# Kernel optimization log

Measured on AMD Instinct MI355X. Metric: run time of the kernel, lower is better.

## Reference

```python
"""Hybrid decoder trunk (2 layers), Hymba-style parallel head groups.

Each layer: RMSNorm -> one combined input projection whose columns are split among
three token mixers running in parallel on the same normalised input:
  A) chunked causal gMLP spatial gating (4 groups x 128 ch, chunks of 128 positions)
  B) differential attention with rotary positions (4 heads, q/k 2x128, v 256)
  C) short gated depthwise causal conv mixer (4 channel groups x 128 ch, width 3)
Each group output is RMS-normalised per head/group, concatenated (2048 wide), scaled by a
learned gain and sent through one output projection; residual add; RMSNorm -> SwiGLU FFN;
residual add. A final RMSNorm ends the trunk.

Inputs: x (BATCH, SEQ, D_MODEL) f32, positions (BATCH, SEQ) int32, per-layer parameters
stacked on a leading DEPTH axis. Output: (BATCH, SEQ, D_MODEL).
"""
import math
import jax, jax.numpy as jnp
from jax import lax

D_MODEL = 2048
BATCH = 8
SEQ = 4096
DEPTH = 2

HEAD_DIM = 128
UNIT = D_MODEL // (4 * HEAD_DIM)
GMLP_GROUPS = UNIT
GMLP_CHUNK = 128
GMLP_WIDTH = GMLP_GROUPS * HEAD_DIM
DIFF_HEADS = UNIT
DIFF_QK_WIDTH = DIFF_HEADS * 2 * HEAD_DIM
DIFF_V_DIM = 2 * HEAD_DIM
DIFF_WIDTH = DIFF_HEADS * DIFF_V_DIM
DIFF_Q_BLOCK = 128
CONV_GROUPS = UNIT
CONV_WIDTH = CONV_GROUPS * HEAD_DIM
CONV_K = 3
MIX_WIDTH = GMLP_WIDTH + DIFF_WIDTH + CONV_WIDTH
IN_PROJ_WIDTH = 2 * GMLP_WIDTH + 2 * DIFF_QK_WIDTH + DIFF_WIDTH + 3 * CONV_WIDTH
SPLIT_IDX = [2 * GMLP_WIDTH,
             2 * GMLP_WIDTH + DIFF_QK_WIDTH,
             2 * GMLP_WIDTH + 2 * DIFF_QK_WIDTH,
             2 * GMLP_WIDTH + 2 * DIFF_QK_WIDTH + DIFF_WIDTH]
D_FF = ((8 * D_MODEL + 3 * 256 - 1) // (3 * 256)) * 256
ROPE_THETA = 10000.0
RMS_EPS = 1e-6
LN_EPS = 1e-5


def rms_norm(x, g):
    xf = x.astype(jnp.float32)
    y = xf * lax.rsqrt(jnp.mean(xf * xf, axis=-1, keepdims=True) + RMS_EPS)
    return (y * g.astype(jnp.float32)).astype(x.dtype)


def group_rms(x):
    xf = x.astype(jnp.float32)
    return (xf * lax.rsqrt(jnp.mean(xf * xf, axis=-1, keepdims=True) + RMS_EPS)).astype(x.dtype)


def rope(x, cos, sin):
    xf = x.astype(jnp.float32)
    x1, x2 = jnp.split(xf, 2, axis=-1)
    out = jnp.concatenate([x1 * cos - x2 * sin, x2 * cos + x1 * sin], axis=-1)
    return out.astype(x.dtype)


def gmlp_mixer(z, ln_g, ln_b, ws, bs):
    b_, s_, _ = z.shape
    z = jax.nn.gelu(z, approximate=False).reshape(b_, s_, 2, GMLP_GROUPS, HEAD_DIM)
    u, v = z[:, :, 0], z[:, :, 1]
    vf = v.astype(jnp.float32)
    mu = jnp.mean(vf, axis=-1, keepdims=True)
    var = jnp.mean(jnp.square(vf - mu), axis=-1, keepdims=True)
    vn = ((vf - mu) * lax.rsqrt(var + LN_EPS) * ln_g.astype(jnp.float32)
          + ln_b.astype(jnp.float32)).astype(v.dtype)
    vn = vn.reshape(b_, s_ // GMLP_CHUNK, GMLP_CHUNK, GMLP_GROUPS, HEAD_DIM)
    causal = jnp.tril(jnp.ones((GMLP_CHUNK, GMLP_CHUNK), dtype=bool))
    w = jnp.where(causal[None], ws, jnp.zeros_like(ws))
    mixed = jnp.einsum('gts,bnsgc->bntgc', w, vn) + jnp.transpose(bs)[:, :, None]
    return u * mixed.reshape(b_, s_, GMLP_GROUPS, HEAD_DIM)


def diff_attention(q, k, v, lam, cos, sin):
    b_, s_, h_, _, d_ = q.shape
    nb = s_ // DIFF_Q_BLOCK
    q = rope(q, cos, sin) * (1.0 / math.sqrt(d_))
    k = rope(k, cos, sin)
    qb = q.reshape(b_, nb, DIFF_Q_BLOCK, h_, 2, d_).transpose(1, 0, 3, 4, 2, 5)
    kt = k.transpose(0, 2, 3, 1, 4)
    vt = v.transpose(0, 2, 1, 3)
    key_pos = jnp.arange(s_)

    def block(args):
        q_blk, i = args
        s = jnp.einsum('bhmqd,bhmkd->bhmqk', q_blk, kt).astype(jnp.float32)
        q_pos = i * DIFF_Q_BLOCK + jnp.arange(DIFF_Q_BLOCK)
        causal = key_pos[None, :] <= q_pos[:, None]
        s = jnp.where(causal, s, -jnp.inf)
        p = jax.nn.softmax(s, axis=-1)
        a = p[:, :, 0] - lam * p[:, :, 1]
        return jnp.einsum('bhqk,bhkd->bhqd', a.astype(vt.dtype), vt)

    o = lax.map(block, (qb, jnp.arange(nb)))
    return o.transpose(1, 0, 3, 2, 4).reshape(b_, s_, h_, 2 * d_)


def short_conv_mixer(bg, cg, hc, conv_w):
    xh = cg * hc
    y = lax.conv_general_dilated(
        xh, conv_w[:, None, :].astype(xh.dtype), window_strides=(1,),
        padding=[(CONV_K - 1, 0)], dimension_numbers=('NWC', 'WIO', 'NWC'),
        feature_group_count=CONV_WIDTH)
    return bg * y


def setup_inputs(seed: int = 0) -> dict:
    key = jax.random.key(seed)
    ks = jax.random.split(key, 20)
    f32 = jnp.float32
    nrm = lambda k, shape, scale: jax.random.normal(k, shape, f32) * scale
    return {
        "x": nrm(ks[0], (BATCH, SEQ, D_MODEL), 1.0),
        "positions": jnp.broadcast_to(jnp.arange(SEQ, dtype=jnp.int32), (BATCH, SEQ)),
        "attn_norm": 1.0 + nrm(ks[1], (DEPTH, D_MODEL), 0.02),
        "w_in": nrm(ks[2], (DEPTH, D_MODEL, IN_PROJ_WIDTH), D_MODEL ** -0.5),
        "gmlp_ln_g": 1.0 + nrm(ks[3], (DEPTH, GMLP_GROUPS, HEAD_DIM), 0.02),
        "gmlp_ln_b": nrm(ks[4], (DEPTH, GMLP_GROUPS, HEAD_DIM), 0.02),
        "gmlp_ws": nrm(ks[5], (DEPTH, GMLP_GROUPS, GMLP_CHUNK, GMLP_CHUNK), GMLP_CHUNK ** -0.5),
        "gmlp_bs": 1.0 + nrm(ks[6], (DEPTH, GMLP_GROUPS, GMLP_CHUNK), 0.02),
        "lambda_q1": nrm(ks[7], (DEPTH, HEAD_DIM), 0.1),
        "lambda_k1": nrm(ks[8], (DEPTH, HEAD_DIM), 0.1),
        "lambda_q2": nrm(ks[9], (DEPTH, HEAD_DIM), 0.1),
        "lambda_k2": nrm(ks[10], (DEPTH, HEAD_DIM), 0.1),
        "conv_w": nrm(ks[11], (DEPTH, CONV_K, CONV_WIDTH), CONV_K ** -0.5),
        "mix_norm": 1.0 + nrm(ks[12], (DEPTH, MIX_WIDTH), 0.02),
        "w_out": nrm(ks[13], (DEPTH, MIX_WIDTH, D_MODEL), MIX_WIDTH ** -0.5),
        "ffn_norm": 1.0 + nrm(ks[14], (DEPTH, D_MODEL), 0.02),
        "w_gate": nrm(ks[15], (DEPTH, D_MODEL, D_FF), D_MODEL ** -0.5),
        "w_up": nrm(ks[16], (DEPTH, D_MODEL, D_FF), D_MODEL ** -0.5),
        "w_down": nrm(ks[17], (DEPTH, D_FF, D_MODEL), D_FF ** -0.5),
        "final_norm": 1.0 + nrm(ks[18], (D_MODEL,), 0.02),
    }


def reference(x, positions, attn_norm, w_in, gmlp_ln_g, gmlp_ln_b, gmlp_ws, gmlp_bs,
              lambda_q1, lambda_k1, lambda_q2, lambda_k2, conv_w, mix_norm, w_out,
              ffn_norm, w_gate, w_up, w_down, final_norm):
    b_, s_, _ = x.shape
    inv_freq = 1.0 / (ROPE_THETA ** (jnp.arange(0, HEAD_DIM, 2, dtype=jnp.float32) / HEAD_DIM))
    ang = positions.astype(jnp.float32)[..., None] * inv_freq
    cos = jnp.cos(ang)[:, :, None, None, :]
    sin = jnp.sin(ang)[:, :, None, None, :]

    for l in range(DEPTH):
        h = rms_norm(x, attn_norm[l])
        z = h @ w_in[l]
        za, zq, zk, zv, zc = jnp.split(z, SPLIT_IDX, axis=-1)

        ya = gmlp_mixer(za, gmlp_ln_g[l], gmlp_ln_b[l], gmlp_ws[l], gmlp_bs[l])

        lam_init = 0.8 - 0.6 * math.exp(-0.3 * l)
        lam = (jnp.exp(jnp.sum(lambda_q1[l].astype(jnp.float32) * lambda_k1[l].astype(jnp.float32)))
               - jnp.exp(jnp.sum(lambda_q2[l].astype(jnp.float32) * lambda_k2[l].astype(jnp.float32)))
               + lam_init)
        yb = diff_attention(zq.reshape(b_, s_, DIFF_HEADS, 2, HEAD_DIM),
                            zk.reshape(b_, s_, DIFF_HEADS, 2, HEAD_DIM),
                            zv.reshape(b_, s_, DIFF_HEADS, DIFF_V_DIM), lam, cos, sin)
        yb = group_rms(yb) * (1.0 - lam_init)

        bg, cg, hc = jnp.split(zc, 3, axis=-1)
        yc = short_conv_mixer(bg, cg, hc, conv_w[l]).reshape(b_, s_, CONV_GROUPS, HEAD_DIM)

        mix = jnp.concatenate([group_rms(ya).reshape(b_, s_, GMLP_WIDTH),
                               yb.reshape(b_, s_, DIFF_WIDTH),
                               group_rms(yc).reshape(b_, s_, CONV_WIDTH)], axis=-1)
        mix = mix * mix_norm[l].astype(mix.dtype)
        x = x + mix @ w_out[l]

        h = rms_norm(x, ffn_norm[l])
        x = x + (jax.nn.silu(h @ w_gate[l]) * (h @ w_up[l])) @ w_down[l]

    return rms_norm(x, final_norm)
```

## Files before the change

kernel.hip:

```cpp
#include <hip/hip_runtime.h>
#include <hip/hip_cooperative_groups.h>
#include <hip/hip_bf16.h>
#include <cstdio>
#include <cstdint>
#include <cmath>
namespace cg = cooperative_groups;
template <int X> __device__ __forceinline__ float swz(float v) { return __int_as_float(__builtin_amdgcn_ds_swizzle(__float_as_int(v), 0x1f | (X << 10))); }
__device__ __forceinline__ float sum32(float v) { auto rr = __builtin_amdgcn_permlane32_swap(__float_as_uint(v), __float_as_uint(v), false, false); return __uint_as_float(rr[0]) + __uint_as_float(rr[1]); }
namespace pg8 {
#define PG8_LAS __attribute__((address_space(3)))
typedef unsigned short bf16_t;
typedef short bf16x8 __attribute__((ext_vector_type(8)));
typedef float f32x4 __attribute__((ext_vector_type(4)));
typedef unsigned u32x4 __attribute__((ext_vector_type(4)));
constexpr int BM = 256, BK = 64, HALF = 128, HTB = HALF * BK * 2  , STAGE_BYTES = 8 * HTB, NXCD = 8, WGM = 8;

__host__ __device__ __forceinline__ int lds_byte(int r, int c) { const int st = (r >> 4) * 2 + (c >> 5), rr = r & 15, cc = c & 31, ob = rr * 64 + cc * 2; return st * 1024 + (ob ^ (((ob >> 9) & 1) << 5)); }
__host__ __device__ __forceinline__ void stage_rc(int b, int& R, int& C) { const int st = b / 1024, sb = b % 1024, swz = sb ^ (((sb >> 9) & 1) << 5); R = (st >> 1) * 16 + swz / 64; C = (st & 1) * 32 + (swz % 64) / 2; }
__host__ __device__ __forceinline__ int perm32(int rho) { const int n = rho >> 4, i = rho & 15; return 8 * (i >> 2) + 4 * n + (i & 3); }

struct Unit { int pm, pn; };
struct Gemm { const bf16_t* A; const bf16_t* Bt; int M, N, K; };

struct StaticOrder {
// ... 28 lines not shown
                for (int bj = 0; bj < 2; ++bj) { const f32x4 v0 = acc[ai][bj][m][0] * rs, v1 = acc[ai][bj][m][1] * rs;
                    u32x4 w; w.x = cvt_pk_bf16(v0[0], v0[1]); w.y = cvt_pk_bf16(v0[2], v0[3]); w.z = cvt_pk_bf16(v1[0], v1[1]); w.w = cvt_pk_bf16(v1[2], v1[3]);
                    *(u32x4*)(rowp + bj * HALF) = w; } }
    }
};
struct EpiIn {
    static constexpr bool PERM = true, AFTER_DRAIN = false, HAS_INIT = false;
    bf16_t* Z; int ldc; RsTab T; bf16_t* QK; bf16_t* V; const float* ctab; const float* stab;
    __device__ __forceinline__ void operator()(const f32x4 (&acc)[2][2][4][2], const Unit& u, int wr, int wc, int fr, int fq) const {
        const int row0 = u.pm * BM + wr * 64 + fr, pn = u.pn;
        if (pn < 4 || pn >= 16) {
            const int col0 = pn * BM + wc * 32 + 8 * fq;
#pragma unroll
            for (int ai = 0; ai < 2; ++ai)
#pragma unroll
                for (int m = 0; m < 4; ++m) { const int row = row0 + ai * HALF + m * 16; const float rs = T.get(u.pm, wr * 64 + fr + ai * HALF + m * 16); bf16_t* rowp = Z + (size_t)row * ldc + col0;
#pragma unroll
                    for (int bj = 0; bj < 2; ++bj) { const f32x4 v0 = acc[ai][bj][m][0] * rs, v1 = acc[ai][bj][m][1] * rs;
                        u32x4 w; w.x = cvt_pk_bf16(v0[0], v0[1]); w.y = cvt_pk_bf16(v0[2], v0[3]); w.z = cvt_pk_bf16(v1[0], v1[1]); w.w = cvt_pk_bf16(v1[2], v1[3]);
                        *(u32x4*)(rowp + bj * HALF) = w; } }
        } else if (pn < 12) {
            const int hd = (pn - 4) * 2 + (wc >> 1), j0 = 32 * (wc & 1) + 8 * fq;
#pragma unroll
            for (int g2 = 0; g2 < 4; ++g2) { const int ai = g2 >> 1, m0 = (g2 & 1) * 2;
                f32x4 tc[2][4];
#pragma unroll
                for (int mm = 0; mm < 2; ++mm) { const size_t tb = (size_t)(row0 + ai * HALF + (m0 + mm) * 16) * 64 + j0;
                    tc[mm][0] = *(const f32x4*)(ctab + tb); tc[mm][1] = *(const f32x4*)(ctab + tb + 4); tc[mm][2] = *(const f32x4*)(stab + tb); tc[mm][3] = *(const f32x4*)(stab + tb + 4); }
#pragma unroll
                for (int mm = 0; mm < 2; ++mm) { const int m = m0 + mm; const int row = row0 + ai * HALF + m * 16; const float rs = T.get(u.pm, wr * 64 + fr + ai * HALF + m * 16);
                    const f32x4 c0 = tc[mm][0], c1 = tc[mm][1], s0 = tc[mm][2], s1 = tc[mm][3];
                    const f32x4 a0 = acc[ai][0][m][0] * rs, a1 = acc[ai][0][m][1] * rs, b0 = acc[ai][1][m][0] * rs, b1 = acc[ai][1][m][1] * rs;
                    const f32x4 p0 = a0 * c0 - b0 * s0, p1 = a1 * c1 - b1 * s1, q0 = b0 * c0 + a0 * s0, q1 = b1 * c1 + a1 * s1;
                    bf16_t* dp = QK + (((size_t)(row >> 12) * 16 + hd) * 4096 + (row & 4095)) * 128 + j0;
                    u32x4 w; w.x = cvt_pk_bf16(p0[0], p0[1]); w.y = cvt_pk_bf16(p0[2], p0[3]); w.z = cvt_pk_bf16(p1[0], p1[1]); w.w = cvt_pk_bf16(p1[2], p1[3]); *(u32x4*)dp = w;
                    w.x = cvt_pk_bf16(q0[0], q0[1]); w.y = cvt_pk_bf16(q0[2], q0[3]); w.z = cvt_pk_bf16(q1[0], q1[1]); w.w = cvt_pk_bf16(q1[2], q1[3]); *(u32x4*)(dp + 64) = w; }
            }
        } else {
#pragma unroll
            for (int ai = 0; ai < 2; ++ai)
#pragma unroll
                for (int m = 0; m < 4; ++m) { const int row = row0 + ai * HALF + m * 16; const float rs = T.get(u.pm, wr * 64 + fr + ai * HALF + m * 16);
#pragma unroll
                    for (int bj = 0; bj < 2; ++bj) { const f32x4 v0 = acc[ai][bj][m][0] * rs, v1 = acc[ai][bj][m][1] * rs;
                        bf16_t* dp = V + (((size_t)(row >> 12) * 8 + (pn - 12) * 2 + bj) * 4096 + (row & 4095)) * 128 + wc * 32 + 8 * fq;
                        u32x4 w; w.x = cvt_pk_bf16(v0[0], v0[1]); w.y = cvt_pk_bf16(v0[2], v0[3]); w.z = cvt_pk_bf16(v1[0], v1[1]); w.w = cvt_pk_bf16(v1[2], v1[3]);
                        *(u32x4*)dp = w; } }
        }
    }
};
__device__ __forceinline__ float swiglu1(float g, float u) { return g * u * __builtin_amdgcn_rcpf(1.0f + __builtin_amdgcn_exp2f(-1.4426950408889634f * g)); }
struct EpiSwiGLU {
    static constexpr bool PERM = true, AFTER_DRAIN = false, HAS_INIT = false;
    bf16_t* O; int ldc; RsTab T;
// ... 433 lines not shown
    if constexpr (F32) {
#pragma unroll
        for (int d0 = 0; d0 < 8; ++d0) S.qr[d0] = pack8(S.tq[2 * d0], S.tq[2 * d0 + 1]); }
    __syncthreads();
#undef RESC
#undef KBASE
#undef ACT
#undef MASKT
#undef SEAM_K0
#undef HALF_STEP
}
#undef ROW
#undef VMW
#undef VMWN
#undef SLOAD_H
#undef SWRITE_HK
#undef SWRITE_HV
#undef SWRITE_H
#undef SLOAD_F
#undef SWRITE_KF
#undef SWRITE_VF

constexpr int P_QB = 128, SHM_VT = 2 * SHM_V;
constexpr int L_K = 0, L_V = 2 * SHM_K, L_P = L_V + 2 * SHM_VT, L_M = L_P + 2 * NW * 2048, L_WS = L_M + 2 * NW * 256, PAIR_LDS_BYTES = L_WS + NW * 256;
__device__ __forceinline__ void pair_core(const bf16* Qp, const bf16* Kp, const bf16* V0p, const bf16* V1p, int P0, char* lds, f32x16 (&o)[4]) {
    int tid_o = threadIdx.x; asm volatile("" : "+v"(tid_o));
    const int tid = tid_o, wid = __builtin_amdgcn_readfirstlane(tid >> 6), lane = tid & 63, r32 = lane & 31, hi = lane >> 5;
    const int wq = wid & 3, half = wid >> 2;
    const int NT = (P0 + P_QB) / KVBLK;
    const int qlo = P0 + wq * QBLK, qm = qlo + r32 - 4 * hi;
    char* K_lds = lds + L_K; char* V_lds = lds + L_V;
    float* ws = (float*)(lds + L_WS) + wid * 64; float* li_l = ws; float* al_l = ws + 32;
    float* Mmine = (float*)(lds + L_M) + wid * 64 + lane; const float* Mpart = (const float*)(lds + L_M) + (wid ^ 4) * 64 + lane;
    u32x4* Pmine = (u32x4*)(lds + L_P + wid * 2048) + lane; const u32x4* Ppart = (const u32x4*)(lds + L_P + (wid ^ 4) * 2048) + lane;
    const int sr = tid >> 4, sc = (tid & 15) * 8, vst0 = v_st(sr, sc), vst1 = v_st(32 + sr, sc), kws = KSWZ(sr, sc * 2);
    const int vb0 = (int)(uintptr_t)V_lds + half * SHM_V + v_rd_base(lane);
    const unsigned sof0 = (unsigned)(sr * D + sc) * 2u;
    bf16x8 qr[8];
#pragma unroll
    for (int d0 = 0; d0 < 8; ++d0) qr[d0] = load8<bf16>(Qp + (size_t)(wq * QBLK + r32) * D + d0 * 16 + hi * 8);
    const char* kb[4];
#pragma unroll
    for (int dd = 0; dd < 4; ++dd) kb[dd] = K_lds + half * (32 * 256) + KSWZ(r32, (dd * 16 + hi * 8) * 2);
    float m_reg = -1e30f, l_reg = 0.f;
#pragma unroll
    for (int d_ = 0; d_ < 4; ++d_) o[d_] = f32x16{};
    bf16x8 st_k0, st_k1, st_v00, st_v01, st_v10, st_v11;
#define PLOAD(k0) do { st_k0 = load8<bf16>(Kp + (size_t)((k0) + sr) * D + sc); st_k1 = load8<bf16>(Kp + (size_t)((k0) + 32 + sr) * D + sc);            \
                       st_v00 = load8<bf16>(V0p + (size_t)((k0) + sr) * D + sc); st_v01 = load8<bf16>(V0p + (size_t)((k0) + 32 + sr) * D + sc);        \
                       st_v10 = load8<bf16>(V1p + (size_t)((k0) + sr) * D + sc); st_v11 = load8<bf16>(V1p + (size_t)((k0) + 32 + sr) * D + sc); } while (0)
#define PWRITE(bf) do { *(bf16x8*)(K_lds + (bf) * SHM_K + kws) = st_k0; *(bf16x8*)(K_lds + (bf) * SHM_K + kws + 32 * 256) = st_k1;                       \
                        *(bf16x8*)(V_lds + (bf) * SHM_VT + vst0) = st_v00; *(bf16x8*)(V_lds + (bf) * SHM_VT + vst1) = st_v01;                             \
                        *(bf16x8*)(V_lds + (bf) * SHM_VT + SHM_V + vst0) = st_v10; *(bf16x8*)(V_lds + (bf) * SHM_VT + SHM_V + vst1) = st_v11; } while (0)
#define PTRRD(dst, base, off) asm volatile("ds_read_b64_tr_b16 %0, %1 offset:%2" : "=&v"(dst) : "v"(base), "i"(off) : "memory")
#define PPV_D0(d0) do { s16x4 l0, l1, l2, l3, h0, h1, h2, h3; constexpr int b_ = v_rd_off(d0, 0, 0);                                                        \
        PTRRD(l0, vbo, b_); PTRRD(h0, vbo, b_ + 2048); PTRRD(l1, vbo, b_ + 4096); PTRRD(h1, vbo, b_ + 6144); PTRRD(l2, vbp, b_); PTRRD(h2, vbp, b_ + 2048); PTRRD(l3, vbp, b_ + 4096); PTRRD(h3, vbp, b_ + 6144); \
        asm volatile("s_waitcnt lgkmcnt(0)" ::: "memory"); SBAR(); __builtin_amdgcn_s_setprio(1);                                                             \
        o[d0] = __builtin_amdgcn_mfma_f32_32x32x16_bf16(own0_, (bf16x8){l0[0], l0[1], l0[2], l0[3], h0[0], h0[1], h0[2], h0[3]}, o[d0], 0, 0, 0);             \
        o[d0] = __builtin_amdgcn_mfma_f32_32x32x16_bf16(own1_, (bf16x8){l1[0], l1[1], l1[2], l1[3], h1[0], h1[1], h1[2], h1[3]}, o[d0], 0, 0, 0);             \
        o[d0] = __builtin_amdgcn_mfma_f32_32x32x16_bf16(pt0, (bf16x8){l2[0], l2[1], l2[2], l2[3], h2[0], h2[1], h2[2], h2[3]}, o[d0], 0, 0, 0);               \
        o[d0] = __builtin_amdgcn_mfma_f32_32x32x16_bf16(pt1, (bf16x8){l3[0], l3[1], l3[2], l3[3], h3[0], h3[1], h3[2], h3[3]}, o[d0], 0, 0, 0); __builtin_amdgcn_s_setprio(0); } while (0)
#define PPV(vbuf, own0, own1) do { const u32x4 q0_ = Ppart[(vbuf) * 1024], q1_ = Ppart[(vbuf) * 1024 + 64];     const bf16x8 pt0 = __builtin_bit_cast(bf16x8, q0_), pt1 = __builtin_bit_cast(bf16x8, q1_), own0_ = own0, own1_ = own1;   \
        const int vbo = vb0 + (vbuf) * SHM_VT + half * 8192, vbp = vb0 + (vbuf) * SHM_VT + (half ^ 1) * 8192; PPV_D0(0); PPV_D0(1); PPV_D0(2); PPV_D0(3); } while (0)
    constexpr float C2 = 1.4426950408889634f * SCALE;
#define PBAR() asm volatile("s_waitcnt lgkmcnt(0)\n\ts_barrier" ::: "memory")
#define PLOADK(k0) do { const char* kt_ = (const char*)Kp + (size_t)(k0) * (D * 2); st_k0 = *(const bf16x8*)(kt_ + sof0); st_k1 = *(const bf16x8*)(kt_ + 32 * D * 2 + sof0); } while (0)
#define PLOADV(k0) do { const char* v0_ = (const char*)V0p + (size_t)(k0) * (D * 2); const char* v1_ = (const char*)V1p + (size_t)(k0) * (D * 2);                          \
                        st_v00 = *(const bf16x8*)(v0_ + sof0); st_v01 = *(const bf16x8*)(v0_ + 32 * D * 2 + sof0); st_v10 = *(const bf16x8*)(v1_ + sof0); st_v11 = *(const bf16x8*)(v1_ + 32 * D * 2 + sof0); } while (0)
#define PWRITEK(bf) do { *(bf16x8*)(K_lds + (bf) * SHM_K + kws) = st_k0; *(bf16x8*)(K_lds + (bf) * SHM_K + kws + 32 * 256) = st_k1; } while (0)
#define PWRITEV(bf) do { *(bf16x8*)(V_lds + (bf) * SHM_VT + vst0) = st_v00; *(bf16x8*)(V_lds + (bf) * SHM_VT + vst1) = st_v01;                            \
                         *(bf16x8*)(V_lds + (bf) * SHM_VT + SHM_V + vst0) = st_v10; *(bf16x8*)(V_lds + (bf) * SHM_VT + SHM_V + vst1) = st_v11; } while (0)
#define PQKT(P, bf) do { P = f32x16{}; bf16x8 kf_[8];                                                                                                     \
        _Pragma("unroll") for (int d0 = 0; d0 < 8; ++d0) kf_[d0] = *reinterpret_cast<const bf16x8*>(kb[d0 & 3] + (d0 >> 2) * 128 + (bf) * SHM_K);            \
        __builtin_amdgcn_s_setprio(1);                                                                                                                  \
        _Pragma("unroll") for (int d0 = 0; d0 < 8; ++d0) P = __builtin_amdgcn_mfma_f32_32x32x16_bf16(kf_[d0], qr[d0], P, 0, 0, 0);                          \
        __builtin_amdgcn_s_setprio(0); } while (0)
#define PMAX(P, t, LM) do { const int kb_ = (t) * KVBLK + half * 32;                                                                                      \
        if (kb_ + 31 > qlo) { const float NEG = -__builtin_inff(); const int dq = qm - kb_;                                                              \
            _Pragma("unroll") for (int r = 0; r < 16; ++r) { const int c = (r & 3) + 8 * (r >> 2); if (dq - c < 0) P[r] = NEG; } }                       \
        LM = fmaxf(fmaxf(P[0], P[1]), P[2]); _Pragma("unroll") for (int r = 3; r < 15; r += 2) LM = fmaxf(fmaxf(LM, P[r]), P[r + 1]); LM = fmaxf(LM, P[15]);                                                                       \
        { auto rr = __builtin_amdgcn_permlane32_swap(__float_as_uint(LM), __float_as_uint(LM), false, false); LM = fmaxf(__uint_as_float(rr[0]), __uint_as_float(rr[1])); } \
        Mmine[((t) & 1) * (NW * 64)] = LM; } while (0)
#define PPK4(P, B_, OUT) do { unsigned a0 = cvtpk(P[B_ + 0], P[B_ + 1]), a1 = cvtpk(P[B_ + 2], P[B_ + 3]), b0 = cvtpk(P[B_ + 4], P[B_ + 5]), b1 = cvtpk(P[B_ + 6], P[B_ + 7]);  \
        auto r0 = __builtin_amdgcn_permlane32_swap(a0, b0, false, false); auto r1 = __builtin_amdgcn_permlane32_swap(a1, b1, false, false);                  \
        u32x4 w = {r0[0], r1[0], r0[1], r1[1]}; OUT = *reinterpret_cast<bf16x8*>(&w); } while (0)
#define PSOFT(P, tt, LM, AL) do { const float pmax = fmaxf(LM, Mpart[((tt) & 1) * (NW * 64)]);                                                           \
        const bool defer = __all((pmax - m_reg) * SCALE <= THR); const float mn = defer ? m_reg : fmaxf(m_reg, pmax);                                    \
        AL = __builtin_amdgcn_exp2f((m_reg - mn) * C2); m_reg = mn; const float mnL = -mn * C2;                                                          \
        _Pragma("unroll") for (int r = 0; r < 16; ++r) P[r] = __builtin_amdgcn_exp2f(fmaf(P[r], C2, mnL));                                               \
        float ps = 0.f; _Pragma("unroll") for (int r = 0; r < 16; ++r) ps += P[r];                                                                        \
        { auto rr = __builtin_amdgcn_permlane32_swap(__float_as_uint(ps), __float_as_uint(ps), false, false); ps = __uint_as_float(rr[0]) + __uint_as_float(rr[1]); } \
        l_reg = l_reg * AL + ps; PPK4(P, 0, pa_o0); PPK4(P, 8, pa_o1);                                                                                    \
        Pmine[((tt) & 1) * 1024] = __builtin_bit_cast(u32x4, pa_o0); Pmine[((tt) & 1) * 1024 + 64] = __builtin_bit_cast(u32x4, pa_o1); } while (0)
#define PRESC(AL) do { if (__any((AL) < 1.f)) { if (hi == 0) al_l[r32] = (AL); asm volatile("s_waitcnt lgkmcnt(0)" ::: "memory");                       \
        _Pragma("unroll") for (int d_ = 0; d_ < 4; ++d_) _Pragma("unroll") for (int r = 0; r < 16; ++r) o[d_][r] *= al_l[crow(r, hi)]; } } while (0)
    bf16x8 pa_o0 = {}, pa_o1 = {};
    f32x16 p_old, p_new; float lm_old, lm_new, alpha;
    PLOADK(0); PWRITEK(0);
    PLOADK(KVBLK);
    {
        const u32x4 z4 = {0u, 0u, 0u, 0u};
#pragma unroll
        for (int i = 0; i < 4; ++i) *(u32x4*)(V_lds + SHM_VT + tid * 16 + i * 8192) = z4;
        Pmine[1024] = z4; Pmine[1024 + 64] = z4;
    }
    PBAR();
    PWRITEK(1); PLOADK((NT > 2 ? 2 : NT - 1) * KVBLK); PLOADV(0);
    PQKT(p_old, 0); PMAX(p_old, 0, lm_old);
    PBAR();
#define PEXP(P, r0) do { _Pragma("unroll") for (int r = (r0); r < (r0) + 8; ++r) P[r] = __builtin_amdgcn_exp2f(fmaf(P[r], C2, mnL_)); } while (0)
#define PSTEP(PO, LMO, PN, LMN, t_, LAST) do { const int bf = (t_) & 1; const int tn = ((t_) + 2 < NT) ? (t_) + 2 : NT - 1;                                     \
        const u32x4 q0_ = Ppart[bf * 1024], q1_ = Ppart[bf * 1024 + 64]; const bf16x8 pt0 = __builtin_bit_cast(bf16x8, q0_), pt1 = __builtin_bit_cast(bf16x8, q1_), own0_ = pa_o0, own1_ = pa_o1;   \
        const int vbo = vb0 + bf * SHM_VT + half * 8192, vbp = vb0 + bf * SHM_VT + (half ^ 1) * 8192;                              \
        PWRITEV(bf ^ 1);                                                                                                                                     \
        if (!(LAST)) { PWRITEK(bf ^ 1); PLOADK(tn * KVBLK); PLOADV((t_) * KVBLK); }                                                                           \
        PPV_D0(0);                                                                                                                                           \
        const float pmax_ = fmaxf(LMO, Mpart[(((t_) - 1) & 1) * (NW * 64)]);                                                                                  \
        const bool defer_ = __all((pmax_ - m_reg) * SCALE <= THR); const float mn_ = defer_ ? m_reg : fmaxf(m_reg, pmax_);                                    \
        alpha = __builtin_amdgcn_exp2f((m_reg - mn_) * C2); m_reg = mn_; const float mnL_ = -mn_ * C2;                                                        \
        PEXP(PO, 0);                                                                                                                                         \
        PPV_D0(1);                                                                                                                                           \
        PEXP(PO, 8);                                                                                                                                         \
        PPV_D0(2);                                                                                                                                           \
        { float ps = 0.f; _Pragma("unroll") for (int r = 0; r < 16; ++r) ps += PO[r];                                                                         \
          auto rr = __builtin_amdgcn_permlane32_swap(__float_as_uint(ps), __float_as_uint(ps), false, false); ps = __uint_as_float(rr[0]) + __uint_as_float(rr[1]); l_reg = l_reg * alpha + ps; } \
        PPV_D0(3);                                                                                                                                           \
        if (!(LAST)) { PQKT(PN, bf); }                                                                                                                        \
        PPK4(PO, 0, pa_o0); PPK4(PO, 8, pa_o1);                                                                                                               \
        Pmine[(bf ^ 1) * 1024] = __builtin_bit_cast(u32x4, pa_o0); Pmine[(bf ^ 1) * 1024 + 64] = __builtin_bit_cast(u32x4, pa_o1);            \
        if (!(LAST)) { PMAX(PN, (t_), LMN); }                                                                                                                 \
        PRESC(alpha);                                                                                                                                        \
        PBAR(); } while (0)
    for (int t = 1; t < NT; t += 2) { PSTEP(p_old, lm_old, p_new, lm_new, t, false); PSTEP(p_new, lm_new, p_old, lm_old, t + 1, (t + 1 == NT)); }
    { PPV((NT - 1) & 1, pa_o0, pa_o1); }
    *Mmine = l_reg;
    PBAR();
    const float l_tot = l_reg + *Mpart;
    if (hi == 0) li_l[r32] = l_tot; asm volatile("s_waitcnt lgkmcnt(0)" ::: "memory");
    float rli[16];
#pragma unroll
    for (int r = 0; r < 16; ++r) rli[r] = __builtin_amdgcn_rcpf(li_l[crow(r, hi)]);
#pragma unroll
    for (int r = 0; r < 16; ++r)
#pragma unroll
        for (int d0 = 0; d0 < 4; ++d0) o[d0][r] *= rli[r];
    PBAR();
#undef PLOAD
#undef PWRITE
#undef PTRRD
#undef PPV_D0
#undef PPV
#undef PPK4
#undef PBAR
#undef PSTEP
#undef PEXP
#undef PLOADK
#undef PLOADV
#undef PWRITEK
#undef PWRITEV
#undef PQKT
#undef PMAX
#undef PSOFT
#undef PRESC
}

__device__ __forceinline__ void diff_block(const bf16* Qp, const bf16* Kp, const bf16* V0p, const bf16* V1p, int P0, char* lds, float lam, float oscale, const float* gain, unsigned short* mixrow0, int plane, u32x4* park) {
    f32x16 o[4];
    for (int mp = 0; mp < 2; ++mp) {
        pair_core(Qp + (size_t)mp * plane, Kp + (size_t)mp * plane, V0p, V1p, P0, lds, o);
        if (mp == 0) { int t2 = threadIdx.x; asm volatile("" : "+v"(t2)); u32x4* pk = park + (t2 >> 6) * 512 + (t2 & 63);
#pragma unroll
            for (int d0 = 0; d0 < 4; ++d0)
#pragma unroll
                for (int j4 = 0; j4 < 2; ++j4) { u32x4 w; w.x = cvtpk(o[d0][8 * j4], o[d0][8 * j4 + 1]); w.y = cvtpk(o[d0][8 * j4 + 2], o[d0][8 * j4 + 3]); w.z = cvtpk(o[d0][8 * j4 + 4], o[d0][8 * j4 + 5]); w.w = cvtpk(o[d0][8 * j4 + 6], o[d0][8 * j4 + 7]);
                    pk[(d0 * 2 + j4) * 64] = w; }
        }
    }
    int tid_o = threadIdx.x; asm volatile("" : "+v"(tid_o));
    const int tid = tid_o, wid = __builtin_amdgcn_readfirstlane(tid >> 6), lane = tid & 63, r32 = lane & 31, hi = lane >> 5, wq = wid & 3, half = wid >> 2;
    unsigned op[4][8];
    { const u32x4* pk = park + wid * 512 + lane;
#pragma unroll
        for (int d0 = 0; d0 < 4; ++d0)
#pragma unroll
            for (int j4 = 0; j4 < 2; ++j4) { const u32x4 w = pk[(d0 * 2 + j4) * 64]; op[d0][4 * j4] = w.x; op[d0][4 * j4 + 1] = w.y; op[d0][4 * j4 + 2] = w.z; op[d0][4 * j4 + 3] = w.w; } }
    float q[16];
#pragma unroll
    for (int r = 0; r < 16; ++r) { q[r] = 0.f;
#pragma unroll
        for (int d0 = 0; d0 < 4; ++d0) { const unsigned w = op[d0][r >> 1]; const float a = (r & 1) ? __uint_as_float(w & 0xffff0000u) : __uint_as_float(w << 16);
            const float d = a - lam * o[d0][r]; o[d0][r] = d; q[r] += d * d; } }
#pragma unroll
    for (int r = 0; r < 16; ++r) { q[r] += swz<1>(q[r]); q[r] += swz<2>(q[r]); q[r] += swz<4>(q[r]); q[r] += swz<8>(q[r]); q[r] += swz<16>(q[r]); }
    float* X = (float*)(lds + L_M) + wid * 64; const float* Xp = (const float*)(lds + L_M) + (wid ^ 4) * 64;
    if (r32 == 0) {
#pragma unroll
        for (int r = 0; r < 16; ++r) X[crow(r, hi)] = q[r];
    }
    asm volatile("s_waitcnt lgkmcnt(0)\n\ts_barrier" ::: "memory");
    float g[4];
// ... 22 lines not shown
#endif
#ifndef REP_GEMM
#define REP_GEMM 1
#endif
#ifndef REP_THIN
#define REP_THIN 1
#endif
#ifndef REP_MIX
#define REP_MIX 1
#endif
#ifndef REP_ATT
#define REP_ATT 1
#endif
constexpr size_t MiB = 1u << 20;
constexpr size_t WS_ROPE = 1 * MiB;
constexpr size_t WS_W = 17 * MiB, W_LAYER = 96 * MiB;
constexpr size_t WO_IN = 0, WO_OUT = 22 * MiB, WO_GU = 30 * MiB, WO_DOWN = 74 * MiB;
constexpr size_t WS_Z = 210 * MiB;
constexpr size_t WS_H = 562 * MiB;
constexpr size_t WS_MIX = 690 * MiB;
constexpr size_t WS_V = 818 * MiB;
constexpr size_t WS_O = 882 * MiB;
constexpr size_t WS_END = 1015 * MiB;
constexpr int LDS_BYTES = 143424;

#define LAS __attribute__((address_space(3)))
typedef unsigned short bf16;
typedef unsigned v4u __attribute__((ext_vector_type(4)));
typedef unsigned v2u __attribute__((ext_vector_type(2)));
typedef float f32x4 __attribute__((ext_vector_type(4)));
typedef short bf16x8 __attribute__((ext_vector_type(8)));
#define LDS_WAIT() asm volatile("s_waitcnt lgkmcnt(0)" ::: "memory")
__device__ __forceinline__ unsigned f2bf(float f) { unsigned u = __builtin_bit_cast(unsigned, f); return (u + 0x7fffu + ((u >> 16) & 1u)) >> 16; }
__device__ __forceinline__ unsigned pk2(float lo, float hi) { return f2bf(lo) | (f2bf(hi) << 16); }
__device__ __forceinline__ float bflo(unsigned w) { return __uint_as_float(w << 16); }
__device__ __forceinline__ float bfhi(unsigned w) { return __uint_as_float(w & 0xffff0000u); }
__device__ __forceinline__ void unpack8(const v4u w, float* f) { f[0] = bflo(w.x); f[1] = bfhi(w.x); f[2] = bflo(w.y); f[3] = bfhi(w.y); f[4] = bflo(w.z); f[5] = bfhi(w.z); f[6] = bflo(w.w); f[7] = bfhi(w.w); }
__device__ __forceinline__ v4u pack8f(const float* f) { v4u w; w.x = pk2(f[0], f[1]); w.y = pk2(f[2], f[3]); w.z = pk2(f[4], f[5]); w.w = pk2(f[6], f[7]); return w; }
__device__ __forceinline__ float wave_sum(float v) { v += swz<1>(v); v += swz<2>(v); v += swz<4>(v); v += swz<8>(v); v += swz<16>(v); return sum32(v); }
__device__ __forceinline__ float gelu_exact(float v) {
    const float av = fabsf(v), t = __builtin_amdgcn_rcpf(av * 0.2316418882f + 1.0f);
    float q = t * 0.5307027145f + (-0.7265760135f); q = q * t + 0.7107068705f; q = q * t + (-0.142248368f); q = q * t + 0.127414796f; q = q * t;
    const float e = __builtin_amdgcn_exp2f((v * v) * (-0.72134752044f));
    const float m = v * (q * e);
    return v < 0.f ? m : v - m;
}

// ... 16 lines not shown
        *(v4u*)(WT + (size_t)(drow0 + n) * K + k0 + 8 * c) = o; }
    LDS_WAIT(); asm volatile("" ::: "memory");
}
__device__ __forceinline__ void x_row_to_bf16(const float* xrow, bf16* orow, float* ssq, int lane) {
    const f32x4* xr = (const f32x4*)xrow + lane; f32x4 v[8]; float s = 0.f;
#pragma unroll
    for (int j = 0; j < 8; ++j) { v[j] = xr[64 * j]; s += (v[j].x * v[j].x + v[j].y * v[j].y) + (v[j].z * v[j].z + v[j].w * v[j].w); }
    s = wave_sum(s);
#pragma unroll
    for (int j = 0; j < 8; ++j) { v2u w; w.x = pk2(v[j].x, v[j].y); w.y = pk2(v[j].z, v[j].w); ((v2u*)orow + lane)[64 * j] = w; }
    if (lane < 8) ssq[lane] = lane == 0 ? s : 0.f;
}
__device__ __forceinline__ void final_row(const bf16* xrow, float ssq, const float* g, float* orow, int lane) {
    const float rstd = 1.0f / sqrtf(ssq * (1.0f / DM) + RMS_EPS);
#pragma unroll
    for (int j = 0; j < 4; ++j) { const int c = 8 * lane + 512 * j; float x[8]; unpack8(*(const v4u*)(xrow + c), x);
        const f32x4 g0 = *(const f32x4*)(g + c), g1 = *(const f32x4*)(g + c + 4);
        *(f32x4*)(orow + c) = (f32x4){x[0] * rstd * g0[0], x[1] * rstd * g0[1], x[2] * rstd * g0[2], x[3] * rstd * g0[3]};
        *(f32x4*)(orow + c + 4) = (f32x4){x[4] * rstd * g1[0], x[5] * rstd * g1[1], x[6] * rstd * g1[2], x[7] * rstd * g1[3]}; }
}
typedef __attribute__((address_space(1))) unsigned gu32;
constexpr size_t WS_CTL = 0, CTL_ZERO_BYTES = 65536; constexpr int CW_BAR = 4096;
constexpr size_t WS_SSQ = 1010 * MiB;
constexpr int MISC_OFF = 139264, PSTAT_OFF = MISC_OFF + 64;
#define XB_TMO      128
#define XB_XCNT(j)  (256  + 64 * (j))
#define XB_XSUB(j)  (1280 + 64 * (j))
#define XB_XGEN(j)  (2304 + 64 * (j))
#define XB_TOP      3328
#define XB_TOPGEN   3392
#define XCD_BAR_WORDS 3456
#define XB_SPIN_CAP (1u << 18)

__device__ __forceinline__ unsigned xb_ld(unsigned* p)              { return __hip_atomic_load(p, __ATOMIC_RELAXED, __HIP_MEMORY_SCOPE_AGENT); }
__device__ __forceinline__ unsigned xb_add(unsigned* p, unsigned v) { return __hip_atomic_fetch_add(p, v, __ATOMIC_RELAXED, __HIP_MEMORY_SCOPE_AGENT); }
__device__ __forceinline__ unsigned xb_xcc_id() { return (unsigned)__builtin_amdgcn_s_getreg((3 << 11) | 20) & 0xFu; }
#define XB_SPIN(cond, bar) do { unsigned _sp = 0; while (cond) { __builtin_amdgcn_s_sleep(1); \
    if ((++_sp & 255u) == 0u) { if (xb_ld(&(bar)[XB_TMO])) break; if (_sp > XB_SPIN_CAP) { atomicAdd(&(bar)[XB_TMO], 1u); break; } } } } while (0)

struct XcdBarrier {
    unsigned* bar; unsigned x;
    volatile LAS unsigned* st;
};

__device__ __forceinline__ XcdBarrier xcd_barrier_post(unsigned* bar, volatile LAS unsigned* st) {
    XcdBarrier b; b.bar = bar; b.x = xb_xcc_id(); b.st = st;
    if (threadIdx.x == 0) (void)xb_add(&bar[XB_XCNT(b.x)], 1u);
// ... 210 lines not shown
        _Pragma("unroll") for (int e = 0; e < 8; ++e) y[e] = w2[e] * (cgv[e] * hcv[e]);                                                                                                                 \
        unpack8(R[3], cgv); unpack8(R[4], hcv); _Pragma("unroll") for (int e = 0; e < 8; ++e) y[e] += f1 * w1[e] * (cgv[e] * hcv[e]);                                                                    \
        unpack8(R[5], cgv); unpack8(R[6], hcv); _Pragma("unroll") for (int e = 0; e < 8; ++e) y[e] += f2 * w0[e] * (cgv[e] * hcv[e]);                                                                    \
        float ss = 0.f; _Pragma("unroll") for (int e = 0; e < 8; ++e) { y[e] *= bg[e]; ss += y[e] * y[e]; }                                                                                             \
        ss += swz<1>(ss); ss += swz<2>(ss); ss += swz<4>(ss); ss += swz<8>(ss);                                                                                                                         \
        const float r = 1.0f / sqrtf(ss * (1.0f / 128.0f) + RMS_EPS);                                                                                                                                   \
        _Pragma("unroll") for (int e = 0; e < 8; ++e) y[e] = y[e] * r * gn[e];                                                                                                                          \
        *(v4u*)(MIX + (size_t)(m_) * DM + 1536 + lane * 8) = pack8f(y); } while (0)
                CLD(ra, gw);
                for (int m = gw; m < M; m += 2 * NGW) {
                    CLD(rb7, m + NGW); CST(ra, m);
                    if (m + 2 * NGW < M) CLD(ra, m + 2 * NGW);
                    CST(rb7, m + NGW); }
#undef CLD
#undef CST
            }
            __syncthreads();
            for (int u = vcu; u < BATCH * 32 * 4; u += G)
                gmlp_unit(u, Z, MIX, (const float*)args.in[4] + l * 512, (const float*)args.in[5] + l * 512, (const float*)args.in[6] + (size_t)l * 4 * 128 * 128, (const float*)args.in[7] + l * 512, mixn, ldsp, tid, lane, wave);
        } else if (k == 2) {
            PHASE_IDS();
            {
                using ab = att::bf16;
                static_assert(att::PAIR_LDS_BYTES <= MISC_OFF, "attention LDS fits the phase region");
                const float lam_init = 0.8f - 0.6f * expf(-0.3f * (float)l);
                const float* lq1 = (const float*)args.in[8] + l * 128; const float* lk1 = (const float*)args.in[9] + l * 128;
                const float* lq2 = (const float*)args.in[10] + l * 128; const float* lk2 = (const float*)args.in[11] + l * 128;
                const float d1 = wave_sum(lq1[lane] * lk1[lane] + lq1[lane + 64] * lk1[lane + 64]), d2 = wave_sum(lq2[lane] * lk2[lane] + lq2[lane + 64] * lk2[lane + 64]);
                const float lam = expf(d1) - expf(d2) + lam_init;
                constexpr int TOTAL = BATCH * 4 * 16;
                for (int L = vcu; L < TOTAL; L += G) {
                    const int bh = L >> 4, xx = L & 15, b = bh >> 2, h = bh & 3;
                    const ab* Kp = (const ab*)QKb + ((size_t)b * 16 + 8 + h * 2) * SEQ * 128; const ab* V0p = (const ab*)VB + ((size_t)b * 8 + h * 2) * SEQ * 128;
                    for (int pass = 0; pass < 2; ++pass) { const int qb = pass ? 31 - xx : xx;
                        const ab* Qp = (const ab*)QKb + (((size_t)b * 16 + h * 2) * SEQ + (size_t)qb * 128) * 128;
                        att::diff_block(Qp, Kp, V0p, V0p + (size_t)SEQ * 128, qb * 128, (char*)lds, lam, 1.0f - lam_init, mixn + 512 + h * 256,
                                        MIX + ((size_t)b * SEQ + (size_t)qb * 128) * DM + 512 + h * 256, SEQ * 128, (att::u32x4*)OB + (size_t)vcu * 4096); }
                }
            }
        } else if (k == 4 || k == 6) {
            const bool dn = (k == 6);
            pg8::Gemm g{dn ? Z : MIX, (const bf16*)(wl + (dn ? WO_DOWN : WO_OUT)), M, DM, dn ? DFF : DM}; pg8::StaticOrder S; S.init(M, DM, G, bx);
            pg8::EpiRes E{Hb, DM, ssq + (size_t)(2 * l + (dn ? 2 : 1)) * M * 8, (LAS float*)(ldsp + PSTAT_OFF)};
            pg8::gemm_phase<pg8::EpiRes, pg8::StaticOrder, PG8_ALIGN, PG8_SP2>(ldsp, g, S, E);
        } else if (k == 5) {
            pg8::Gemm g{Hb, (const bf16*)(wl + WO_GU), M, 2 * DFF, DM}; pg8::StaticOrder S; S.init(M, 2 * DFF, G, bx);
            const float* sqp = ssq + (size_t)(2 * l + 1) * M * 8;
// ... 60 lines not shown
```

Measured before the change: 7.560 ms.

## Restructure diff-attention pipeline: single P buffer, prefetch next pass Q/K, shrink LDS

Reworks the attention inner loop so P exchange between wave halves uses one LDS buffer with an extra barrier per step, instead of the double-buffered, software-pipelined PV/softmax interleave. The Q and first K tile for the second component pass are prefetched into registers at the end of the first pass. The shared-memory footprint drops, which lowers LDS_BYTES and MISC_OFF, and the RoPE epilogue loads cos/sin tables for four rows at once. The aim is to cut LDS use and hide Q/K load latency between passes, at the cost of losing the overlap of PV matmuls with exp computation and adding a barrier per KV step.

```diff
diff --git a/kernel.hip b/kernel.hip
--- a/kernel.hip
+++ b/kernel.hip
@@ -74,14 +74,14 @@
         } else if (pn < 12) {
             const int hd = (pn - 4) * 2 + (wc >> 1), j0 = 32 * (wc & 1) + 8 * fq;
 #pragma unroll
-            for (int g2 = 0; g2 < 4; ++g2) { const int ai = g2 >> 1, m0 = (g2 & 1) * 2;
-                f32x4 tc[2][4];
-#pragma unroll
-                for (int mm = 0; mm < 2; ++mm) { const size_t tb = (size_t)(row0 + ai * HALF + (m0 + mm) * 16) * 64 + j0;
-                    tc[mm][0] = *(const f32x4*)(ctab + tb); tc[mm][1] = *(const f32x4*)(ctab + tb + 4); tc[mm][2] = *(const f32x4*)(stab + tb); tc[mm][3] = *(const f32x4*)(stab + tb + 4); }
-#pragma unroll
-                for (int mm = 0; mm < 2; ++mm) { const int m = m0 + mm; const int row = row0 + ai * HALF + m * 16; const float rs = T.get(u.pm, wr * 64 + fr + ai * HALF + m * 16);
-                    const f32x4 c0 = tc[mm][0], c1 = tc[mm][1], s0 = tc[mm][2], s1 = tc[mm][3];
+            for (int ai = 0; ai < 2; ++ai) {
+                f32x4 tc[4][4];
+#pragma unroll
+                for (int m = 0; m < 4; ++m) { const size_t tb = (size_t)(row0 + ai * HALF + m * 16) * 64 + j0;
+                    tc[m][0] = *(const f32x4*)(ctab + tb); tc[m][1] = *(const f32x4*)(ctab + tb + 4); tc[m][2] = *(const f32x4*)(stab + tb); tc[m][3] = *(const f32x4*)(stab + tb + 4); }
+#pragma unroll
+                for (int m = 0; m < 4; ++m) { const int row = row0 + ai * HALF + m * 16; const float rs = T.get(u.pm, wr * 64 + fr + ai * HALF + m * 16);
+                    const f32x4 c0 = tc[m][0], c1 = tc[m][1], s0 = tc[m][2], s1 = tc[m][3];
                     const f32x4 a0 = acc[ai][0][m][0] * rs, a1 = acc[ai][0][m][1] * rs, b0 = acc[ai][1][m][0] * rs, b1 = acc[ai][1][m][1] * rs;
                     const f32x4 p0 = a0 * c0 - b0 * s0, p1 = a1 * c1 - b1 * s1, q0 = b0 * c0 + a0 * s0, q1 = b1 * c1 + a1 * s1;
                     bf16_t* dp = QK + (((size_t)(row >> 12) * 16 + hd) * 4096 + (row & 4095)) * 128 + j0;
@@ -561,8 +561,8 @@
 #undef SWRITE_VF
 
 constexpr int P_QB = 128, SHM_VT = 2 * SHM_V;
-constexpr int L_K = 0, L_V = 2 * SHM_K, L_P = L_V + 2 * SHM_VT, L_M = L_P + 2 * NW * 2048, L_WS = L_M + 2 * NW * 256, PAIR_LDS_BYTES = L_WS + NW * 256;
-__device__ __forceinline__ void pair_core(const bf16* Qp, const bf16* Kp, const bf16* V0p, const bf16* V1p, int P0, char* lds, f32x16 (&o)[4]) {
+constexpr int L_K = 0, L_V = 2 * SHM_K, L_P = L_V + 2 * SHM_VT, L_M = L_P + NW * 2048, L_WS = L_M + 2 * NW * 256, PAIR_LDS_BYTES = L_WS + NW * 256;
+template <bool HAVE, bool PRE> __device__ __forceinline__ void pair_core(const bf16* Qp, const bf16* Kp, const bf16* V0p, const bf16* V1p, int P0, char* lds, f32x16 (&o)[4], bf16x8 (&sq)[8], bf16x8& sk0, bf16x8& sk1, const bf16* Qn, const bf16* Kn) {
     int tid_o = threadIdx.x; asm volatile("" : "+v"(tid_o));
     const int tid = tid_o, wid = __builtin_amdgcn_readfirstlane(tid >> 6), lane = tid & 63, r32 = lane & 31, hi = lane >> 5;
     const int wq = wid & 3, half = wid >> 2;
@@ -576,15 +576,16 @@
     const int vb0 = (int)(uintptr_t)V_lds + half * SHM_V + v_rd_base(lane);
     const unsigned sof0 = (unsigned)(sr * D + sc) * 2u;
     bf16x8 qr[8];
-#pragma unroll
-    for (int d0 = 0; d0 < 8; ++d0) qr[d0] = load8<bf16>(Qp + (size_t)(wq * QBLK + r32) * D + d0 * 16 + hi * 8);
+    bf16x8 st_k0, st_k1, st_v00, st_v01, st_v10, st_v11;
+    if constexpr (HAVE) { st_k0 = sk0; st_k1 = sk1; } else { st_k0 = *(const bf16x8*)((const char*)Kp + sof0); st_k1 = *(const bf16x8*)((const char*)Kp + 32 * D * 2 + sof0); }
+#pragma unroll
+    for (int d0 = 0; d0 < 8; ++d0) { if constexpr (HAVE) qr[d0] = sq[d0]; else qr[d0] = load8<bf16>(Qp + (size_t)(wq * QBLK + r32) * D + d0 * 16 + hi * 8); }
     const char* kb[4];
 #pragma unroll
     for (int dd = 0; dd < 4; ++dd) kb[dd] = K_lds + half * (32 * 256) + KSWZ(r32, (dd * 16 + hi * 8) * 2);
     float m_reg = -1e30f, l_reg = 0.f;
 #pragma unroll
     for (int d_ = 0; d_ < 4; ++d_) o[d_] = f32x16{};
-    bf16x8 st_k0, st_k1, st_v00, st_v01, st_v10, st_v11;
 #define PLOAD(k0) do { st_k0 = load8<bf16>(Kp + (size_t)((k0) + sr) * D + sc); st_k1 = load8<bf16>(Kp + (size_t)((k0) + 32 + sr) * D + sc);            \
                        st_v00 = load8<bf16>(V0p + (size_t)((k0) + sr) * D + sc); st_v01 = load8<bf16>(V0p + (size_t)((k0) + 32 + sr) * D + sc);        \
                        st_v10 = load8<bf16>(V1p + (size_t)((k0) + sr) * D + sc); st_v11 = load8<bf16>(V1p + (size_t)((k0) + 32 + sr) * D + sc); } while (0)
@@ -599,7 +600,7 @@
         o[d0] = __builtin_amdgcn_mfma_f32_32x32x16_bf16(own1_, (bf16x8){l1[0], l1[1], l1[2], l1[3], h1[0], h1[1], h1[2], h1[3]}, o[d0], 0, 0, 0);             \
         o[d0] = __builtin_amdgcn_mfma_f32_32x32x16_bf16(pt0, (bf16x8){l2[0], l2[1], l2[2], l2[3], h2[0], h2[1], h2[2], h2[3]}, o[d0], 0, 0, 0);               \
         o[d0] = __builtin_amdgcn_mfma_f32_32x32x16_bf16(pt1, (bf16x8){l3[0], l3[1], l3[2], l3[3], h3[0], h3[1], h3[2], h3[3]}, o[d0], 0, 0, 0); __builtin_amdgcn_s_setprio(0); } while (0)
-#define PPV(vbuf, own0, own1) do { const u32x4 q0_ = Ppart[(vbuf) * 1024], q1_ = Ppart[(vbuf) * 1024 + 64];     const bf16x8 pt0 = __builtin_bit_cast(bf16x8, q0_), pt1 = __builtin_bit_cast(bf16x8, q1_), own0_ = own0, own1_ = own1;   \
+#define PPV(vbuf, own0, own1) do { const u32x4 q0_ = Ppart[0], q1_ = Ppart[64]; const bf16x8 pt0 = __builtin_bit_cast(bf16x8, q0_), pt1 = __builtin_bit_cast(bf16x8, q1_), own0_ = own0, own1_ = own1;   \
         const int vbo = vb0 + (vbuf) * SHM_VT + half * 8192, vbp = vb0 + (vbuf) * SHM_VT + (half ^ 1) * 8192; PPV_D0(0); PPV_D0(1); PPV_D0(2); PPV_D0(3); } while (0)
     constexpr float C2 = 1.4426950408889634f * SCALE;
 #define PBAR() asm volatile("s_waitcnt lgkmcnt(0)\n\ts_barrier" ::: "memory")
@@ -630,48 +631,34 @@
         float ps = 0.f; _Pragma("unroll") for (int r = 0; r < 16; ++r) ps += P[r];                                                                        \
         { auto rr = __builtin_amdgcn_permlane32_swap(__float_as_uint(ps), __float_as_uint(ps), false, false); ps = __uint_as_float(rr[0]) + __uint_as_float(rr[1]); } \
         l_reg = l_reg * AL + ps; PPK4(P, 0, pa_o0); PPK4(P, 8, pa_o1);                                                                                    \
-        Pmine[((tt) & 1) * 1024] = __builtin_bit_cast(u32x4, pa_o0); Pmine[((tt) & 1) * 1024 + 64] = __builtin_bit_cast(u32x4, pa_o1); } while (0)
+        Pmine[0] = __builtin_bit_cast(u32x4, pa_o0); Pmine[64] = __builtin_bit_cast(u32x4, pa_o1); } while (0)
 #define PRESC(AL) do { if (__any((AL) < 1.f)) { if (hi == 0) al_l[r32] = (AL); asm volatile("s_waitcnt lgkmcnt(0)" ::: "memory");                       \
         _Pragma("unroll") for (int d_ = 0; d_ < 4; ++d_) _Pragma("unroll") for (int r = 0; r < 16; ++r) o[d_][r] *= al_l[crow(r, hi)]; } } while (0)
     bf16x8 pa_o0 = {}, pa_o1 = {};
     f32x16 p_old, p_new; float lm_old, lm_new, alpha;
-    PLOADK(0); PWRITEK(0);
-    PLOADK(KVBLK);
-    {
-        const u32x4 z4 = {0u, 0u, 0u, 0u};
-#pragma unroll
-        for (int i = 0; i < 4; ++i) *(u32x4*)(V_lds + SHM_VT + tid * 16 + i * 8192) = z4;
-        Pmine[1024] = z4; Pmine[1024 + 64] = z4;
-    }
+    PWRITEK(0);
     PBAR();
-    PWRITEK(1); PLOADK((NT > 2 ? 2 : NT - 1) * KVBLK); PLOADV(0);
+    PLOADK(KVBLK); PLOADV(0);
     PQKT(p_old, 0); PMAX(p_old, 0, lm_old);
     PBAR();
-#define PEXP(P, r0) do { _Pragma("unroll") for (int r = (r0); r < (r0) + 8; ++r) P[r] = __builtin_amdgcn_exp2f(fmaf(P[r], C2, mnL_)); } while (0)
-#define PSTEP(PO, LMO, PN, LMN, t_, LAST) do { const int bf = (t_) & 1; const int tn = ((t_) + 2 < NT) ? (t_) + 2 : NT - 1;                                     \
-        const u32x4 q0_ = Ppart[bf * 1024], q1_ = Ppart[bf * 1024 + 64]; const bf16x8 pt0 = __builtin_bit_cast(bf16x8, q0_), pt1 = __builtin_bit_cast(bf16x8, q1_), own0_ = pa_o0, own1_ = pa_o1;   \
-        const int vbo = vb0 + bf * SHM_VT + half * 8192, vbp = vb0 + bf * SHM_VT + (half ^ 1) * 8192;                              \
+    PWRITEK(1);
+    PBAR();
+#define PSTEP(PO, LMO, PN, LMN, t_, LAST) do { const int bf = (t_) & 1; const int tn = ((t_) + 1 < NT) ? (t_) + 1 : NT - 1;                                     \
         PWRITEV(bf ^ 1);                                                                                                                                     \
-        if (!(LAST)) { PWRITEK(bf ^ 1); PLOADK(tn * KVBLK); PLOADV((t_) * KVBLK); }                                                                           \
-        PPV_D0(0);                                                                                                                                           \
-        const float pmax_ = fmaxf(LMO, Mpart[(((t_) - 1) & 1) * (NW * 64)]);                                                                                  \
-        const bool defer_ = __all((pmax_ - m_reg) * SCALE <= THR); const float mn_ = defer_ ? m_reg : fmaxf(m_reg, pmax_);                                    \
-        alpha = __builtin_amdgcn_exp2f((m_reg - mn_) * C2); m_reg = mn_; const float mnL_ = -mn_ * C2;                                                        \
-        PEXP(PO, 0);                                                                                                                                         \
-        PPV_D0(1);                                                                                                                                           \
-        PEXP(PO, 8);                                                                                                                                         \
-        PPV_D0(2);                                                                                                                                           \
-        { float ps = 0.f; _Pragma("unroll") for (int r = 0; r < 16; ++r) ps += PO[r];                                                                         \
-          auto rr = __builtin_amdgcn_permlane32_swap(__float_as_uint(ps), __float_as_uint(ps), false, false); ps = __uint_as_float(rr[0]) + __uint_as_float(rr[1]); l_reg = l_reg * alpha + ps; } \
-        PPV_D0(3);                                                                                                                                           \
-        if (!(LAST)) { PQKT(PN, bf); }                                                                                                                        \
-        PPK4(PO, 0, pa_o0); PPK4(PO, 8, pa_o1);                                                                                                               \
-        Pmine[(bf ^ 1) * 1024] = __builtin_bit_cast(u32x4, pa_o0); Pmine[(bf ^ 1) * 1024 + 64] = __builtin_bit_cast(u32x4, pa_o1);            \
+        if (!(LAST)) { PLOADK(tn * KVBLK); PLOADV((t_) * KVBLK); PQKT(PN, bf); }                                                                              \
+        PSOFT(PO, (t_) - 1, LMO, alpha);                                                                                                                     \
         if (!(LAST)) { PMAX(PN, (t_), LMN); }                                                                                                                 \
         PRESC(alpha);                                                                                                                                        \
+        PBAR();                                                                                                                                              \
+        if (!(LAST)) { PWRITEK(bf ^ 1); }                                                                                                                     \
+        PPV(bf ^ 1, pa_o0, pa_o1);                                                                                                                           \
         PBAR(); } while (0)
     for (int t = 1; t < NT; t += 2) { PSTEP(p_old, lm_old, p_new, lm_new, t, false); PSTEP(p_new, lm_new, p_old, lm_old, t + 1, (t + 1 == NT)); }
-    { PPV((NT - 1) & 1, pa_o0, pa_o1); }
+    if constexpr (PRE) {
+#pragma unroll
+        for (int d0 = 0; d0 < 8; ++d0) sq[d0] = load8<bf16>(Qn + (size_t)(wq * QBLK + r32) * D + d0 * 16 + hi * 8);
+        sk0 = *(const bf16x8*)((const char*)Kn + sof0); sk1 = *(const bf16x8*)((const char*)Kn + 32 * D * 2 + sof0);
+    }
     *Mmine = l_reg;
     PBAR();
     const float l_tot = l_reg + *Mpart;
@@ -692,7 +679,6 @@
 #undef PPK4
 #undef PBAR
 #undef PSTEP
-#undef PEXP
 #undef PLOADK
 #undef PLOADV
 #undef PWRITEK
@@ -705,16 +691,15 @@
 
 __device__ __forceinline__ void diff_block(const bf16* Qp, const bf16* Kp, const bf16* V0p, const bf16* V1p, int P0, char* lds, float lam, float oscale, const float* gain, unsigned short* mixrow0, int plane, u32x4* park) {
     f32x16 o[4];
-    for (int mp = 0; mp < 2; ++mp) {
-        pair_core(Qp + (size_t)mp * plane, Kp + (size_t)mp * plane, V0p, V1p, P0, lds, o);
-        if (mp == 0) { int t2 = threadIdx.x; asm volatile("" : "+v"(t2)); u32x4* pk = park + (t2 >> 6) * 512 + (t2 & 63);
-#pragma unroll
-            for (int d0 = 0; d0 < 4; ++d0)
-#pragma unroll
-                for (int j4 = 0; j4 < 2; ++j4) { u32x4 w; w.x = cvtpk(o[d0][8 * j4], o[d0][8 * j4 + 1]); w.y = cvtpk(o[d0][8 * j4 + 2], o[d0][8 * j4 + 3]); w.z = cvtpk(o[d0][8 * j4 + 4], o[d0][8 * j4 + 5]); w.w = cvtpk(o[d0][8 * j4 + 6], o[d0][8 * j4 + 7]);
-                    pk[(d0 * 2 + j4) * 64] = w; }
-        }
-    }
+    bf16x8 sq[8], sk0, sk1;
+    pair_core<false, true>(Qp, Kp, V0p, V1p, P0, lds, o, sq, sk0, sk1, Qp + (size_t)plane, Kp + (size_t)plane);
+    { int t2 = threadIdx.x; asm volatile("" : "+v"(t2)); u32x4* pk = park + (t2 >> 6) * 512 + (t2 & 63);
+#pragma unroll
+        for (int d0 = 0; d0 < 4; ++d0)
+#pragma unroll
+            for (int j4 = 0; j4 < 2; ++j4) { u32x4 w; w.x = cvtpk(o[d0][8 * j4], o[d0][8 * j4 + 1]); w.y = cvtpk(o[d0][8 * j4 + 2], o[d0][8 * j4 + 3]); w.z = cvtpk(o[d0][8 * j4 + 4], o[d0][8 * j4 + 5]); w.w = cvtpk(o[d0][8 * j4 + 6], o[d0][8 * j4 + 7]);
+                pk[(d0 * 2 + j4) * 64] = w; } }
+    pair_core<true, false>(Qp + (size_t)plane, Kp + (size_t)plane, V0p, V1p, P0, lds, o, sq, sk0, sk1, Qp, Kp);
     int tid_o = threadIdx.x; asm volatile("" : "+v"(tid_o));
     const int tid = tid_o, wid = __builtin_amdgcn_readfirstlane(tid >> 6), lane = tid & 63, r32 = lane & 31, hi = lane >> 5, wq = wid & 3, half = wid >> 2;
     unsigned op[4][8];
@@ -783,7 +768,7 @@
 constexpr size_t WS_V = 818 * MiB;
 constexpr size_t WS_O = 882 * MiB;
 constexpr size_t WS_END = 1015 * MiB;
-constexpr int LDS_BYTES = 143424;
+constexpr int LDS_BYTES = 136192;
 
 #define LAS __attribute__((address_space(3)))
 typedef unsigned short bf16;
@@ -846,7 +831,7 @@
 typedef __attribute__((address_space(1))) unsigned gu32;
 constexpr size_t WS_CTL = 0, CTL_ZERO_BYTES = 65536; constexpr int CW_BAR = 4096;
 constexpr size_t WS_SSQ = 1010 * MiB;
-constexpr int MISC_OFF = 139264, PSTAT_OFF = MISC_OFF + 64;
+constexpr int MISC_OFF = 131072, PSTAT_OFF = 131072 + 64;
 #define XB_TMO      128
 #define XB_XCNT(j)  (256  + 64 * (j))
 #define XB_XSUB(j)  (1280 + 64 * (j))
@@ -1103,7 +1088,7 @@
             PHASE_IDS();
             {
                 using ab = att::bf16;
-                static_assert(att::PAIR_LDS_BYTES <= MISC_OFF, "attention LDS fits the phase region");
+                static_assert(att::PAIR_LDS_BYTES <= 131072, "attention LDS fits the phase region");
                 const float lam_init = 0.8f - 0.6f * expf(-0.3f * (float)l);
                 const float* lq1 = (const float*)args.in[8] + l * 128; const float* lk1 = (const float*)args.in[9] + l * 128;
                 const float* lq2 = (const float*)args.in[10] + l * 128; const float* lk2 = (const float*)args.in[11] + l * 128;
```

After: 7.544 ms (median of 2 runs). Within noise of the previous version (-0.2%).
